# Optimization experiments

Hardware: AMD Instinct MI355X
Metric: run time of the kernel (lower is better)

The kernel has to match this reference:

```python
import jax
import jax.numpy as jnp
from jax import lax
import numpy as np

D_MODEL = 1024
BATCH = 8
SEQ = 4096
DEPTH = 2

A_HEADS = 4
A_DK = 64
A_DV = 64
B_HEADS = 8
B_GROUPS = 2
B_HPG = B_HEADS // B_GROUPS
B_DH = 64
C_HEADS = 4
C_DH = 64
MIX_WIDTH = A_HEADS * A_DV + B_HEADS * B_DH + C_HEADS * C_DH
D_FF = 4 * D_MODEL
ROPE_THETA = 500000.0
ROT_DIM = B_DH // 4
EPS = 1e-6
NEG_BIG = -1e30
POS_BIG = 1e30
TINY = 1e-30
HGRN_CHUNK = 64
CMP_BLOCK = 32
CMP_STRIDE = 16
CMP_HIDDEN = 128
SEL_BLOCK = 64
SEL_TOPK = 16
WINDOW = 512
NSA_QBLOCK = 64
FOX_QBLOCK = 128

IN_SPLIT = (
    A_HEADS * A_DK, A_HEADS * A_DK, A_HEADS * A_DV, A_HEADS * A_DV,
    B_HEADS * B_DH,
    B_GROUPS * B_DH, B_GROUPS * B_DH,
    B_GROUPS * B_DH, B_GROUPS * B_DH,
    B_GROUPS * B_DH, B_GROUPS * B_DH,
    3 * B_HEADS,
    C_HEADS * C_DH, C_HEADS * C_DH, C_HEADS * C_DH, C_HEADS,
)
IN_WIDTH = sum(IN_SPLIT)


def _rmsnorm(x, g):
    xf = x.astype(jnp.float32)
    var = jnp.mean(xf * xf, axis=-1, keepdims=True)
    return xf * lax.rsqrt(var + EPS) * g.astype(jnp.float32)


def _rope_partial(x, pos):
    half = ROT_DIM // 2
    inv_freq = jnp.power(jnp.float32(ROPE_THETA), -jnp.arange(0, ROT_DIM, 2, dtype=jnp.float32) / ROT_DIM)
    ang = pos.astype(jnp.float32)[:, None] * inv_freq[None, :]
    ang = ang.reshape((1, pos.shape[0]) + (1,) * (x.ndim - 3) + (half,))
    cos, sin = jnp.cos(ang), jnp.sin(ang)
    x1 = x[..., :half]
    x2 = x[..., half:ROT_DIM]
    return jnp.concatenate([x1 * cos - x2 * sin, x2 * cos + x1 * sin, x[..., ROT_DIM:]], axis=-1)


def _masked_softmax(logits, mask):
    logits = jnp.where(mask, logits.astype(jnp.float32), NEG_BIG)
    m = jnp.max(logits, axis=-1, keepdims=True)
    p = jnp.where(mask, jnp.exp(logits - m), 0.0)
    return p / jnp.maximum(jnp.sum(p, axis=-1, keepdims=True), TINY)


def _hgrn2(q, f_logit, i_val, g_out, lb, onorm_g):
    bsz, seq = q.shape[0], q.shape[1]
    lb = lb.reshape(A_HEADS, A_DK)
    z = f_logit.astype(jnp.float32).reshape(bsz, seq, A_HEADS, A_DK)
    f = lb + (1.0 - lb) * jax.nn.sigmoid(z)
    log_f = jnp.log(jnp.maximum(f, TINY))
    k = (1.0 - lb) * jax.nn.sigmoid(-z)
    qf = q.astype(jnp.float32).reshape(bsz, seq, A_HEADS, A_DK) * (A_DK ** -0.5)
    v = i_val.astype(jnp.float32).reshape(bsz, seq, A_HEADS, A_DV)
    n_chunks = seq // HGRN_CHUNK

    def to_chunks(t):
        return t.reshape(bsz, n_chunks, HGRN_CHUNK, A_HEADS, -1).transpose(1, 0, 3, 2, 4)

    causal = jnp.tril(jnp.ones((HGRN_CHUNK, HGRN_CHUNK), dtype=bool))

    def step(state, inp):
        qc, kc, vc, gc = inp
        G = jnp.cumsum(gc, axis=2)
        o_inter = jnp.einsum('bhtk,bhkv->bhtv', qc * jnp.exp(G), state)
        diff = G[:, :, :, None, :] - G[:, :, None, :, :]
        decay = jnp.exp(jnp.where(causal[:, :, None], diff, NEG_BIG))
        scores = jnp.einsum('bhtk,bhsk,bhtsk->bhts', qc, kc, decay)
        o_intra = jnp.einsum('bhts,bhsv->bhtv', scores, vc)
        g_last = G[:, :, -1:, :]
        k_dec = kc * jnp.exp(g_last - G)
        state = state * jnp.exp(g_last[:, :, 0, :])[..., None] + jnp.einsum('bhsk,bhsv->bhkv', k_dec, vc)
        return state, o_inter + o_intra

    state0 = jnp.zeros((bsz, A_HEADS, A_DK, A_DV), jnp.float32)
    _, o = lax.scan(step, state0, (to_chunks(qf), to_chunks(k), to_chunks(v), to_chunks(log_f)))
    o = o.transpose(1, 0, 3, 2, 4).reshape(bsz, seq, A_HEADS, A_DV)
    gate = jax.nn.silu(g_out.astype(jnp.float32)).reshape(bsz, seq, A_HEADS, A_DV)
    o = _rmsnorm(o, onorm_g) * gate
    return o.reshape(bsz, seq, A_HEADS * A_DV)


def _nsa(q, k_cmp, v_cmp, k_slc, v_slc, k_win, v_win, gates, qn_g, kn_g, cmp_pos, cmp_w1, cmp_w2):
    bsz, seq = q.shape[0], q.shape[1]
    pos = jnp.arange(seq)
    qh = _rope_partial(_rmsnorm(q.reshape(bsz, seq, B_GROUPS, B_HPG, B_DH), qn_g), pos) * (B_DH ** -0.5)
    ks = _rope_partial(_rmsnorm(k_slc.reshape(bsz, seq, B_GROUPS, B_DH), kn_g), pos)
    kw = _rope_partial(_rmsnorm(k_win.reshape(bsz, seq, B_GROUPS, B_DH), kn_g), pos)
    vs = v_slc.astype(jnp.float32).reshape(bsz, seq, B_GROUPS, B_DH)
    vw = v_win.astype(jnp.float32).reshape(bsz, seq, B_GROUPS, B_DH)

    n_sub = CMP_BLOCK // CMP_STRIDE
    n_cmp = seq // CMP_STRIDE - n_sub + 1

    def compress(t, which):
        sub = t.astype(jnp.float32).reshape(bsz, seq // CMP_STRIDE, CMP_STRIDE, B_GROUPS, B_DH)
        blocks = jnp.concatenate([sub[:, m:m + n_cmp] for m in range(n_sub)], axis=2)
        blocks = blocks + cmp_pos[which][None, None, :, None, :]
        flat = blocks.transpose(0, 1, 3, 2, 4).reshape(bsz, n_cmp, B_GROUPS, CMP_BLOCK * B_DH)
        hidden = jax.nn.gelu(flat @ cmp_w1[which])
        return hidden @ cmp_w2[which]

    cmp_end = jnp.arange(n_cmp) * CMP_STRIDE + CMP_BLOCK - 1
    kc = _rope_partial(_rmsnorm(compress(k_cmp.reshape(bsz, seq, B_GROUPS, B_DH), 0), kn_g), cmp_end)
    vc = compress(v_cmp.reshape(bsz, seq, B_GROUPS, B_DH), 1)

    n_sel = seq // SEL_BLOCK
    ci = np.arange(n_cmp)[:, None]
    sj = np.arange(n_sel)[None, :]
    c_start = ci * CMP_STRIDE
    overlap = jnp.asarray(((c_start <= sj * SEL_BLOCK + SEL_BLOCK - 1)
                           & (c_start + CMP_BLOCK - 1 >= sj * SEL_BLOCK)).astype(np.float32))
    topk = min(SEL_TOPK, n_sel)
    kb = ks.reshape(bsz, n_sel, SEL_BLOCK, B_GROUPS, B_DH).transpose(0, 3, 1, 2, 4)
    vb = vs.reshape(bsz, n_sel, SEL_BLOCK, B_GROUPS, B_DH).transpose(0, 3, 1, 2, 4)
    kw_pad = jnp.pad(kw, ((0, 0), (WINDOW, 0), (0, 0), (0, 0)))
    vw_pad = jnp.pad(vw, ((0, 0), (WINDOW, 0), (0, 0), (0, 0)))
    gate = jax.nn.sigmoid(gates.astype(jnp.float32)).reshape(bsz, seq, 3, B_GROUPS, B_HPG)
    b_idx = jnp.arange(bsz)[:, None, None, None]
    g_idx = jnp.arange(B_GROUPS)[None, :, None, None]
    sel_off = jnp.arange(SEL_BLOCK)
    win_off = jnp.arange(WINDOW + NSA_QBLOCK)
    blk_ids = jnp.arange(n_sel)

    def block_fn(blk):
        q0 = blk * NSA_QBLOCK
        t = q0 + jnp.arange(NSA_QBLOCK)
        qb = lax.dynamic_slice_in_dim(qh, q0, NSA_QBLOCK, axis=1)
        s_c = jnp.einsum('bqghd,bngd->bghqn', qb, kc)
        p_c = _masked_softmax(s_c, cmp_end[None, :] <= t[:, None])
        o_c = jnp.einsum('bghqn,bngd->bqghd', p_c, vc)
        imp = jnp.einsum('bghqn,nj->bgqj', p_c, overlap)
        cur = (t // SEL_BLOCK)[:, None]
        forced = (blk_ids[None, :] == 0) | (blk_ids[None, :] == cur) | (blk_ids[None, :] == cur - 1)
        imp = jnp.where(forced, POS_BIG, imp)
        imp = jnp.where(blk_ids[None, :] * SEL_BLOCK > t[:, None], NEG_BIG, imp)
        vals, idx = lax.top_k(imp, topk)
        k_sel = kb[b_idx, g_idx, idx]
        v_sel = vb[b_idx, g_idx, idx]
        s_s = jnp.einsum('bqghd,bgqkld->bghqkl', qb, k_sel).reshape(bsz, B_GROUPS, B_HPG, NSA_QBLOCK, topk * SEL_BLOCK)
        key_pos = idx[..., None] * SEL_BLOCK + sel_off
        m_s = (key_pos <= t[None, None, :, None, None]) & (vals > NEG_BIG * 0.5)[..., None]
        m_s = m_s.reshape(bsz, B_GROUPS, 1, NSA_QBLOCK, topk * SEL_BLOCK)
        p_s = _masked_softmax(s_s, m_s).reshape(bsz, B_GROUPS, B_HPG, NSA_QBLOCK, topk, SEL_BLOCK)
        o_s = jnp.einsum('bghqkl,bgqkld->bqghd', p_s, v_sel)
        kwb = lax.dynamic_slice_in_dim(kw_pad, q0, WINDOW + NSA_QBLOCK, axis=1)
        vwb = lax.dynamic_slice_in_dim(vw_pad, q0, WINDOW + NSA_QBLOCK, axis=1)
        kpos = q0 - WINDOW + win_off
        m_w = (kpos[None, :] >= 0) & (kpos[None, :] <= t[:, None]) & (kpos[None, :] > t[:, None] - WINDOW)
        s_w = jnp.einsum('bqghd,bkgd->bghqk', qb, kwb)
        p_w = _masked_softmax(s_w, m_w)
        o_w = jnp.einsum('bghqk,bkgd->bqghd', p_w, vwb)
        gb = lax.dynamic_slice_in_dim(gate, q0, NSA_QBLOCK, axis=1)
        return gb[:, :, 0, :, :, None] * o_c + gb[:, :, 1, :, :, None] * o_s + gb[:, :, 2, :, :, None] * o_w

    out = lax.map(block_fn, jnp.arange(seq // NSA_QBLOCK))
    return out.transpose(1, 0, 2, 3, 4, 5).reshape(bsz, seq, B_HEADS * B_DH)


def _fox(q, k, v, f_logit, qn_g, kn_g, fb):
    bsz, seq = q.shape[0], q.shape[1]
    qh = _rmsnorm(q.reshape(bsz, seq, C_HEADS, C_DH), qn_g) * (C_DH ** -0.5)
    kh = _rmsnorm(k.reshape(bsz, seq, C_HEADS, C_DH), kn_g)
    vh = v.astype(jnp.float32).reshape(bsz, seq, C_HEADS, C_DH)
    log_f = jax.nn.log_sigmoid(f_logit.astype(jnp.float32) + fb.astype(jnp.float32))
    c = jnp.cumsum(log_f, axis=1).transpose(0, 2, 1)
    kpos = jnp.arange(seq)

    def block_fn(blk):
        q0 = blk * FOX_QBLOCK
        t = q0 + jnp.arange(FOX_QBLOCK)
        qb = lax.dynamic_slice_in_dim(qh, q0, FOX_QBLOCK, axis=1)
        cq = lax.dynamic_slice_in_dim(c, q0, FOX_QBLOCK, axis=2)
        s = jnp.einsum('bqhd,bkhd->bhqk', qb, kh) + cq[..., None] - c[:, :, None, :]
        p = _masked_softmax(s, kpos[None, :] <= t[:, None])
        return jnp.einsum('bhqk,bkhd->bqhd', p, vh)

    out = lax.map(block_fn, jnp.arange(seq // FOX_QBLOCK))
    return out.transpose(1, 0, 2, 3, 4).reshape(bsz, seq, C_HEADS * C_DH)


def setup_inputs(seed: int = 0) -> dict:
    key = jax.random.key(seed)
    ks = jax.random.split(key, 17)

    def nrm(k, shape, scale):
        return jax.random.normal(k, shape, jnp.float32) * scale

    return {
        'x': nrm(ks[0], (BATCH, SEQ, D_MODEL), 1.0),
        'norm1_g': 1.0 + nrm(ks[1], (DEPTH, D_MODEL), 0.02),
        'w_in': nrm(ks[2], (DEPTH, D_MODEL, IN_WIDTH), D_MODEL ** -0.5),
        'hgrn_lb_logits': nrm(ks[3], (DEPTH, A_HEADS * A_DK), 0.1),
        'hgrn_onorm_g': 1.0 + nrm(ks[4], (DEPTH, A_DV), 0.02),
        'nsa_qn_g': 1.0 + nrm(ks[5], (DEPTH, B_DH), 0.02),
        'nsa_kn_g': 1.0 + nrm(ks[6], (DEPTH, B_DH), 0.02),
        'nsa_cmp_pos': nrm(ks[7], (DEPTH, 2, CMP_BLOCK, B_DH), 0.02),
        'nsa_cmp_w1': nrm(ks[8], (DEPTH, 2, CMP_BLOCK * B_DH, CMP_HIDDEN), (CMP_BLOCK * B_DH) ** -0.5),
# ... rest of the reference not shown
```

## Files before the change

### kernel.hip

```cpp
#include <hip/hip_runtime.h>
#include <hip/hip_cooperative_groups.h>
#include <stdint.h>
#include <cstdio>
namespace cg = cooperative_groups;

#ifndef MULTI_LAUNCH
#define MULTI_LAUNCH 0
#endif

typedef unsigned short bf16_t;
typedef short bf16x8 __attribute__((ext_vector_type(8)));
typedef float f32x4 __attribute__((ext_vector_type(4)));
typedef unsigned long long u64;
typedef __attribute__((address_space(3))) unsigned* ldsp_t;
typedef unsigned u32x16 __attribute__((ext_vector_type(16)));
typedef unsigned u32x8 __attribute__((ext_vector_type(8)));
#define DEVI __device__ __forceinline__

constexpr int T_TOK = 32768, SEQ = 4096, DM = 1024, DFF = 4096;
constexpr int PJ_LD = 3072;
constexpr int NW_IN = 3100, NW_IN_PAD = 3328;
constexpr int NPHASE = 15;

constexpr size_t OFF_WIN = 0;
// ... 445 lines not shown
        for (int i = 0; i < 16; ++i) { Gs[(seg * 16 + i) * 65 + k] = off + gl[i]; KKs[(seg * 16 + i) * 65 + k] = kkv[i]; }
        __syncthreads();
    }
    const int I = w;
    const int tq = 16 * I + l15;
    bf16x8 qt[2], qg[2];
#pragma unroll
    for (int ks = 0; ks < 2; ++ks) {
        float a[8], g8[8];
#pragma unroll
        for (int j = 0; j < 8; ++j) {
            const int k = ks * 32 + quad * 8 + j;
            const float G = Gs[tq * 65 + k], q = Qs[tq * 65 + k];
            const float gref = (I == 0) ? 0.f : Gs[(16 * I - 1) * 65 + k];
            a[j] = q * __expf(G - gref); g8[j] = q * __expf(G);
        }
        qt[ks] = mk8(pk2(a[0], a[1]), pk2(a[2], a[3]), pk2(a[4], a[5]), pk2(a[6], a[7]));
        qg[ks] = mk8(pk2(g8[0], g8[1]), pk2(g8[2], g8[3]), pk2(g8[4], g8[5]), pk2(g8[6], g8[7]));
    }
    f32x4 O[4];
#pragma unroll
    for (int vt = 0; vt < 4; ++vt) O[vt] = (f32x4){0.f, 0.f, 0.f, 0.f};
    const bf16_t* st = (const bf16_t*)(p.ws + OFF_ST) + (size_t)u * 4096;
#pragma unroll
    for (int vt = 0; vt < 4; ++vt)
#pragma unroll
        for (int ks = 0; ks < 2; ++ks) O[vt] = mfma(ld8(st + (vt * 16 + l15) * 64 + ks * 32 + quad * 8), qg[ks], O[vt]);
    const bf16_t* vtp = VT + ((size_t)(h * 8 + b) * 64) * 4096 + c * 64;
    for (int Jp = 0; Jp <= (I >> 1); ++Jp) {
        f32x4 sc[2];
#pragma unroll
        for (int jj = 0; jj < 2; ++jj) {
            const int J = 2 * Jp + jj;
            sc[jj] = (f32x4){0.f, 0.f, 0.f, 0.f};
            if (J <= I) {
                const int s = 16 * J + l15;
#pragma unroll
                for (int ks = 0; ks < 2; ++ks) {
                    float a[8];
#pragma unroll
                    for (int j = 0; j < 8; ++j) {
                        const int k = ks * 32 + quad * 8 + j;
                        const float gref = (I == 0) ? 0.f : Gs[(16 * I - 1) * 65 + k];
                        a[j] = KKs[s * 65 + k] * __expf(gref - Gs[s * 65 + k]);
                    }
                    sc[jj] = mfma(mk8(pk2(a[0], a[1]), pk2(a[2], a[3]), pk2(a[4], a[5]), pk2(a[6], a[7])), qt[ks], sc[jj]);
                }
#pragma unroll
                for (int j = 0; j < 4; ++j) { const int s2 = 16 * J + quad * 4 + j; if (s2 > tq) sc[jj][j] = 0.f; }
            }
        }
        const bf16x8 P = mk8(pk2(sc[0][0], sc[0][1]), pk2(sc[0][2], sc[0][3]), pk2(sc[1][0], sc[1][1]), pk2(sc[1][2], sc[1][3]));
#pragma unroll
        for (int vt = 0; vt < 4; ++vt) {
            const bf16_t* r = vtp + (size_t)(vt * 16 + l15) * 4096 + 32 * Jp + quad * 4;
            O[vt] = mfma(ld4x2(r, r + 16), P, O[vt]);
        }
    }
    float ss = 0.f;
#pragma unroll
    for (int vt = 0; vt < 4; ++vt)
#pragma unroll
        for (int j = 0; j < 4; ++j) ss += O[vt][j] * O[vt][j];
    ss += __shfl_xor(ss, 16); ss += __shfl_xor(ss, 32);
    const float r = rsqrtf(ss * (1.0f / 64.0f) + 1e-6f);
    const size_t token = (size_t)b * 4096 + c * 64 + tq;
    bf16_t* mix = (bf16_t*)(p.ws + OFF_ACT);
#pragma unroll
    for (int vt = 0; vt < 4; ++vt) {
        const int v0 = vt * 16 + quad * 4;
        const float4 og = *(const float4*)(p.onorm_g + L * 64 + v0);
        const uint2 gz = *(const uint2*)(proj + token * PJ_LD + 768 + h * 64 + v0);
        const float g0 = bflo(gz.x), g1 = bfhi(gz.x), g2 = bflo(gz.y), g3 = bfhi(gz.y);
        const float o0 = O[vt][0] * r * og.x * (g0 / (1.0f + __expf(-g0))), o1 = O[vt][1] * r * og.y * (g1 / (1.0f + __expf(-g1)));
        const float o2 = O[vt][2] * r * og.z * (g2 / (1.0f + __expf(-g2))), o3 = O[vt][3] * r * og.w * (g3 / (1.0f + __expf(-g3)));
        uint2 o; o.x = pk2(o0, o1); o.y = pk2(o2, o3);
        *(uint2*)(mix + token * DM + h * 64 + v0) = o;
    }
    __syncthreads();
}

__device__ void compress_unit(const Params& p, int L, int u, char* lds) {
    const int tid = otid(), lane = tid & 63, w = tid >> 6, quad = lane >> 4, l15 = lane & 15;
    const int which = u & 1, g = (u >> 1) & 1, b = (u >> 2) & 7, ntile = u >> 5;
    const bf16_t* proj = (const bf16_t*)(p.ws + OFF_BIG);
    const bf16_t* w1t = (const bf16_t*)(p.ws + OFF_W1T) + (size_t)(L * 2 + which) * 128 * 2048;
    const bf16_t* w2t = (const bf16_t*)(p.ws + OFF_W2T) + (size_t)(L * 2 + which) * 64 * 128;
    const float* cbias = (const float*)(p.ws + OFF_CBIAS) + (L * 2 + which) * 128;
    bf16_t* Hs = (bf16_t*)lds + w * 16 * 136;
    const int nrow = ntile * 64 + w * 16 + l15;
    int tokbase = 16 * nrow; if (tokbase > 4096 - 32) tokbase = 4096 - 32;
    const bf16_t* xa = proj + ((size_t)b * 4096 + tokbase) * PJ_LD + (which ? 1664 : 1536) + g * 64;
    f32x4 acc[8];
#pragma unroll
    for (int i = 0; i < 8; ++i) acc[i] = (f32x4){0.f, 0.f, 0.f, 0.f};
#pragma unroll 2
    for (int kk = 0; kk < 64; ++kk) {
        const int l = kk >> 1, d = (kk & 1) * 32 + quad * 8;
        const bf16x8 a = ld8(xa + (size_t)l * PJ_LD + d);
#pragma unroll
        for (int ni = 0; ni < 8; ++ni) acc[ni] = mfma(a, ld8(w1t + (size_t)(ni * 16 + l15) * 2048 + kk * 32 + quad * 8), acc[ni]);
    }
#pragma unroll
    for (int ni = 0; ni < 8; ++ni) { const float bsv = cbias[ni * 16 + l15];
#pragma unroll
        for (int j = 0; j < 4; ++j) { const float x = acc[ni][j] + bsv;
            const float uu = 0.7978845608028654f * (x + 0.044715f * x * x * x);
            const float th = 1.0f - 2.0f / (1.0f + __expf(2.0f * uu));
            Hs[(quad * 4 + j) * 136 + ni * 16 + l15] = f2bf(0.5f * x * (1.0f + th)); } }
    __syncthreads();
    f32x4 o[4];
#pragma unroll
    for (int i = 0; i < 4; ++i) o[i] = (f32x4){0.f, 0.f, 0.f, 0.f};
#pragma unroll
    for (int ks = 0; ks < 4; ++ks) { const bf16x8 a = *(const bf16x8*)(Hs + l15 * 136 + ks * 32 + quad * 8);
#pragma unroll
        for (int ni = 0; ni < 4; ++ni) o[ni] = mfma(a, ld8(w2t + (size_t)(ni * 16 + l15) * 128 + ks * 32 + quad * 8), o[ni]); }
    const int nb = ntile * 64 + w * 16 + quad * 4;
    if (which == 0) {
        bf16_t* kc = (bf16_t*)(p.ws + OFF_KC) + (size_t)(b * 2 + g) * 256 * 64;
        const float* rope = (const float*)(p.ws + OFF_ROPE);
#pragma unroll
        for (int j = 0; j < 4; ++j) {
            const int n = nb + j;
            float ss = o[0][j] * o[0][j] + o[1][j] * o[1][j] + o[2][j] * o[2][j] + o[3][j] * o[3][j];
            ss += __shfl_xor(ss, 1); ss += __shfl_xor(ss, 2); ss += __shfl_xor(ss, 4); ss += __shfl_xor(ss, 8);
            const float r = rsqrtf(ss * (1.0f / 64.0f) + 1e-6f);
            float v[4];
#pragma unroll
            for (int ni = 0; ni < 4; ++ni) v[ni] = o[ni][j] * r * p.nsa_kn_g[L * 64 + ni * 16 + l15];
            int pos = 16 * n + 31; if (pos > 4095) pos = 4095;
            const float cs = rope[pos * 16 + (l15 & 7)], sn = rope[pos * 16 + 8 + (l15 & 7)];
            const float pp = __shfl_xor(v[0], 8);
            v[0] = (l15 < 8) ? (v[0] * cs - pp * sn) : (v[0] * cs + pp * sn);
#pragma unroll
            for (int ni = 0; ni < 4; ++ni) kc[(size_t)n * 64 + ni * 16 + l15] = (n < 255) ? f2bf(v[ni]) : (bf16_t)0;
        }
    } else {
        bf16_t* vct = (bf16_t*)(p.ws + OFF_VCT) + (size_t)(b * 2 + g) * 64 * 256;
#pragma unroll
        for (int ni = 0; ni < 4; ++ni) {
            float v0 = o[ni][0], v1 = o[ni][1], v2 = o[ni][2], v3 = o[ni][3];
            if (nb + 3 >= 255) v3 = 0.f;
            uint2 ov; ov.x = pk2(v0, v1); ov.y = pk2(v2, v3);
            *(uint2*)(vct + (size_t)(ni * 16 + l15) * 256 + nb) = ov;
        }
    }
    __syncthreads();
}

__device__ void foxc_job(const Params& p, int L, int bh, char* lds) {
    const int tid = otid(), lane = tid & 63, w = tid >> 6, b = bh >> 2, h = bh & 3;
    const float* gates = (const float*)(p.ws + OFF_GATES);
    float* cc = (float*)(p.ws + OFF_FOXC) + (size_t)bh * 4096;
    float* wtot = (float*)lds;
    const float fb = p.fox_fb[L * 4 + h];
    float v[16];
#pragma unroll
    for (int i = 0; i < 16; ++i) v[i] = gates[((size_t)b * 4096 + tid * 16 + i) * 32 + 24 + h] + fb;
    float run = 0.f;
#pragma unroll
    for (int i = 0; i < 16; ++i) { const float x = v[i]; run += (x >= 0.f) ? -log1pf(__expf(-x)) : (x - log1pf(__expf(x))); v[i] = run; }
    float incl = run;
#pragma unroll
    for (int o = 1; o < 64; o <<= 1) { const float t = __shfl_up(incl, o); if (lane >= o) incl += t; }
    if (lane == 63) wtot[w] = incl;
    __syncthreads();
    float pre = incl - run;
#pragma unroll
    for (int s = 0; s < 4; ++s) if (s < w) pre += wtot[s];
#pragma unroll
    for (int i = 0; i < 4; ++i) { const float k2 = 1.4426950408889634f;
        *(float4*)(cc + tid * 16 + i * 4) = make_float4((pre + v[4 * i]) * k2, (pre + v[4 * i + 1]) * k2, (pre + v[4 * i + 2]) * k2, (pre + v[4 * i + 3]) * k2); }
    __syncthreads();
}

constexpr int KV_BUF = 16384;
DEVI void tile_glds(const bf16_t* Kg, int ldk, const bf16_t* Vg, int ldv, char* buf, int tid) {
    const int w = tid >> 6, i = tid & 63;
#pragma unroll
    for (int jj = 0; jj < 2; ++jj) {
        const int j = w * 2 + jj, row = 8 * j + (i >> 3), slot = i & 7;
        const bf16_t* kp = Kg + (size_t)row * ldk + ((slot ^ (row & 7)) << 3);
        const bf16_t* vp = Vg + (size_t)row * ldv + ((slot ^ ((row >> 1) & 7)) << 3);
        __builtin_amdgcn_global_load_lds((const unsigned*)kp, (ldsp_t)(unsigned)(size_t)(buf + j * 1024), 16, 0, 0);
        __builtin_amdgcn_global_load_lds((const unsigned*)vp, (ldsp_t)(unsigned)(size_t)(buf + 8192 + j * 1024), 16, 0, 0);
    }
}
DEVI void lds_kf(const char* buf, int kh, int lane, bf16x8 (&kf)[2][2]) {
    const int quad = lane >> 4, l15 = lane & 15;
#pragma unroll
    for (int t2 = 0; t2 < 2; ++t2)
#pragma unroll
        for (int ks = 0; ks < 2; ++ks) { const int row = kh * 32 + t2 * 16 + l15, ch = ks * 4 + quad; kf[t2][ks] = *(const bf16x8*)(buf + row * 128 + ((ch ^ (row & 7)) << 4)); }
}
DEVI void lds_vf(const char* buf, int kh, int lane, bf16x8 (&vf)[4]) {
    const int quad = lane >> 4, l15 = lane & 15;
#pragma unroll
    for (int dt = 0; dt < 4; ++dt) { const int d = dt * 16 + l15, u0 = kh * 8 + quad, u1 = u0 + 4;
        const uint2 a = *(const uint2*)(buf + 8192 + d * 128 + ((u0 ^ (d & 14)) << 3)), b = *(const uint2*)(buf + 8192 + d * 128 + ((u1 ^ (d & 14)) << 3));
        vf[dt] = mk8(a.x, a.y, b.x, b.y); }
}

template <class MaskF>
DEVI void attn_block64(const char* buf, int kbase, const char* ql, int q0o, int q1o, int qstride, const float* cb, f32x4 (&O)[4][4], float (&m)[4], float (&l)[4], int lane, MaskF maskf) {
    const int quad = lane >> 4;
#pragma unroll
    for (int kh = 0; kh < 2; ++kh) {
        bf16x8 kf[2][2], vf[4];
        lds_kf(buf, kh, lane, kf); lds_vf(buf, kh, lane, vf);
        float ck[8] = {0.f, 0.f, 0.f, 0.f, 0.f, 0.f, 0.f, 0.f};
        if (cb) { const float4 c0 = *(const float4*)(cb + kbase + kh * 32 + quad * 4), c1 = *(const float4*)(cb + kbase + kh * 32 + 16 + quad * 4);
            ck[0] = c0.x; ck[1] = c0.y; ck[2] = c0.z; ck[3] = c0.w; ck[4] = c1.x; ck[5] = c1.y; ck[6] = c1.z; ck[7] = c1.w; }
#pragma unroll
        for (int nt = 0; nt < 4; ++nt) {
            f32x4 s0 = (f32x4){0.f, 0.f, 0.f, 0.f}, s1 = s0;
            { const bf16x8 qa = *(const bf16x8*)(ql + nt * qstride + q0o), qb_ = *(const bf16x8*)(ql + nt * qstride + q1o);
              s0 = mfma(kf[0][0], qa, s0); s1 = mfma(kf[1][0], qa, s1); s0 = mfma(kf[0][1], qb_, s0); s1 = mfma(kf[1][1], qb_, s1); }
            float sv[8]; float mx = -1e30f;
#pragma unroll
            for (int e = 0; e < 8; ++e) { sv[e] = (e < 4) ? s0[e & 3] : s1[e & 3]; const int key = kbase + kh * 32 + (e >> 2) * 16 + quad * 4 + (e & 3);
                const bool ok = maskf(nt, ck[e], key, sv[e]); sv[e] = ok ? sv[e] : -__builtin_huge_valf(); mx = fmaxf(mx, sv[e]); }
            mx = fmaxf(mx, __shfl_xor(mx, 16)); mx = fmaxf(mx, __shfl_xor(mx, 32));
            const float mn = fmaxf(m[nt], mx), alpha = __builtin_amdgcn_exp2f(m[nt] - mn);
            float pv[8]; float rs = 0.f;
#pragma unroll
            for (int e = 0; e < 8; ++e) { pv[e] = __builtin_amdgcn_exp2f(sv[e] - mn); rs += pv[e]; }
            rs += __shfl_xor(rs, 16); rs += __shfl_xor(rs, 32);
            l[nt] = l[nt] * alpha + rs; m[nt] = mn;
// ... 155 lines not shown
#pragma unroll
        for (int dt = 0; dt < 4; ++dt)
#pragma unroll
            for (int nt = 0; nt < 4; ++nt) O[dt][nt] = (f32x4){0.f, 0.f, 0.f, 0.f};
        const u64 tiles = uni & ((blk == 63) ? ~0ull : ((2ull << blk) - 1ull));
        attn_stream(tiles, proj + (size_t)b * 4096 * PJ_LD + 1792 + g * 64, PJ_LD, VT + ((size_t)((4 + g) * 8 + b) * 64) * 4096, 4096, kvbuf, 0, 63, ql, q0o, q1o, qstride, nullptr, O, m, l, tid, lane,
                    [&](int nt, float ckv, int key, int jb, float& s) { return (((sm >> jb) & 1ull) != 0) && (key <= tq); });
        const float4 gv = *(const float4*)(gates + token * 32 + 1 * 8 + g * 4);
        const float sc[4] = {gv.x / fmaxf(l[0], 1e-30f), gv.y / fmaxf(l[1], 1e-30f), gv.z / fmaxf(l[2], 1e-30f), gv.w / fmaxf(l[3], 1e-30f)};
        attn_store2(mix, token0, 0, mixcol, 64, O, sc, lane, true);
    }
    {
#pragma unroll
        for (int nt = 0; nt < 4; ++nt) { m[nt] = -1e30f; l[nt] = 0.f; }
#pragma unroll
        for (int dt = 0; dt < 4; ++dt)
#pragma unroll
            for (int nt = 0; nt < 4; ++nt) O[dt][nt] = (f32x4){0.f, 0.f, 0.f, 0.f};
        const int jlo = blk > 8 ? blk - 8 : 0;
        const u64 upto = (blk == 63) ? ~0ull : ((2ull << blk) - 1ull);
        const u64 tiles = upto & ~((1ull << jlo) - 1ull);
        attn_stream(tiles, proj + (size_t)b * 4096 * PJ_LD + 2048 + g * 64, PJ_LD, VT + ((size_t)((6 + g) * 8 + b) * 64) * 4096, 4096, kvbuf, 0, 63, ql, q0o, q1o, qstride, nullptr, O, m, l, tid, lane,
                    [&](int nt, float ckv, int key, int jb, float& s) { return (key <= tq) && (key + 512 > tq); });
        const float4 gv = *(const float4*)(gates + token * 32 + 2 * 8 + g * 4);
        const float sc[4] = {gv.x / fmaxf(l[0], 1e-30f), gv.y / fmaxf(l[1], 1e-30f), gv.z / fmaxf(l[2], 1e-30f), gv.w / fmaxf(l[3], 1e-30f)};
        attn_store2(mix, token0, 0, mixcol, 64, O, sc, lane, true);
    }
    __syncthreads();
}

__device__ void fox_unit(const Params& p, int L, int b, int h, int qb, char* lds) {
    const int tid = otid(), lane = tid & 63, w = tid >> 6, quad = lane >> 4, l15 = lane & 15;
    const bf16_t* proj = (const bf16_t*)(p.ws + OFF_BIG); const bf16_t* VT = (const bf16_t*)(p.ws + OFF_BIG + OFF_VT_IN_BIG);
    bf16_t* mix = (bf16_t*)(p.ws + OFF_ACT);
    const float* cc = (const float*)(p.ws + OFF_FOXC) + (size_t)(b * 4 + h) * 4096;
    const int q0 = qb * 256 + w * 64; const size_t token0 = (size_t)b * 4096 + q0;
    int tq[4]; float cq[4];
#pragma unroll
    for (int nt = 0; nt < 4; ++nt) { tq[nt] = q0 + nt * 16 + l15; cq[nt] = cc[tq[nt]]; }
    char* Qs = lds + 32768;
#pragma unroll
    for (int t = 0; t < 8; ++t) { const int idx = t * 64 + lane, rr = idx >> 3, c = idx & 7;
        const uint4 v = *(const uint4*)(proj + (token0 + rr) * PJ_LD + 2304 + h * 64 + c * 8);
        *(uint4*)(Qs + (w * 64 + rr) * 128 + ((c ^ (rr & 7)) << 4)) = v; }
    const char* ql = Qs + (w * 64 + l15) * 128; const int q0o = ((quad) ^ (l15 & 7)) << 4, q1o = ((4 + quad) ^ (l15 & 7)) << 4; const int qstride = 2048;
    __syncthreads();
    f32x4 O[4][4]; float m[4], l[4];
#pragma unroll
    for (int nt = 0; nt < 4; ++nt) { m[nt] = -1e30f; l[nt] = 0.f; }
#pragma unroll
    for (int dt = 0; dt < 4; ++dt)
#pragma unroll
        for (int nt = 0; nt < 4; ++nt) O[dt][nt] = (f32x4){0.f, 0.f, 0.f, 0.f};
    const int jmax = qb * 4 + 3;
    int jlo_w, jlo_b;
    { const float cq0 = cc[q0]; int lo = 0, hi = qb * 4 + w;
      while (lo < hi) { const int mid = (lo + hi) >> 1; if (cq0 - cc[mid * 64 + 63] >= -202.f) hi = mid; else lo = mid + 1; }
      jlo_w = lo; }
    { const float cq0 = cc[qb * 256]; int lo = 0, hi = qb * 4;
      while (lo < hi) { const int mid = (lo + hi) >> 1; if (cq0 - cc[mid * 64 + 63] >= -202.f) hi = mid; else lo = mid + 1; }
      jlo_b = lo; }
    const u64 tiles = ((jmax == 63) ? ~0ull : ((2ull << jmax) - 1ull)) & ~((1ull << jlo_b) - 1ull);
    attn_stream(tiles, proj + (size_t)b * 4096 * PJ_LD + 2560 + h * 64, PJ_LD, VT + ((size_t)((8 + h) * 8 + b) * 64) * 4096, 4096, lds, jlo_w, qb * 4 + w, ql, q0o, q1o, qstride, cc, O, m, l, tid, lane,
                [&](int nt, float ckv, int key, int jb, float& s) { s += cq[nt] - ckv; return key <= tq[nt]; });
    float sc[4];
#pragma unroll
    for (int nt = 0; nt < 4; ++nt) sc[nt] = 1.0f / fmaxf(l[nt], 1e-30f);
    attn_store2(mix, token0, 16, 768 + h * 64, 0, O, sc, lane, false);
}

__device__ void mixA_phase(const Params& p, int L, char* lds);
DEVI int next_unit(const Params& p, int idx, char* lds) {
    int* slot = (int*)(lds + LDS_BYTES - 16);
    const unsigned g = blockIdx.x & 7u;
    unsigned* ctr = (unsigned*)(p.ws + OFF_XBAR) + 10240 + (idx * 8 + (int)g) * 64;
    __syncthreads();
    if (otid() == 0) *slot = (int)(g + 8u * atomicAdd(ctr, 1u));
    __syncthreads();
    return *slot;
}
__device__ void mixA_phase(const Params& p, int L, char* lds) {
#pragma unroll 1
    for (;;) {
        const int job = next_unit(p, L * 4 + 3, lds); if (job >= 160 + 512) break;
        if (job < 128) compress_unit(p, L, job, lds);
        else if (job < 160) foxc_job(p, L, job - 128, lds);
        else {
#pragma unroll 1
            for (int u = (job - 160) * 4; u < (job - 160) * 4 + 4; ++u) hgrn_a_unit(p, L, u, lds);
        }
    }
}
__device__ void mixB_phase(const Params& p, int L, char* lds) {
#pragma unroll 1
    for (;;) { const int f = next_unit(p, L * 4 + 0, lds); if (f >= 512) break; const int qb = 15 - (f >> 5), bh = f & 31; fox_unit(p, L, bh >> 2, bh & 3, qb, lds); }
#pragma unroll 1
    for (;;) { const int n = next_unit(p, L * 4 + 1, lds); if (n >= 1024) break; const int blk = 63 - (n >> 4), bg = n & 15; nsa_unit(p, L, bg >> 1, bg & 1, blk, lds); }
#pragma unroll 1
    for (;;) { const int c = next_unit(p, L * 4 + 2, lds); if (c >= 1024) break;
#pragma unroll 1
        for (int u = c * 2; u < c * 2 + 2; ++u) hgrn_c_unit(p, L, u, lds); }
}


#define XB_TMO      128
#define XB_XCNT(j)  (256  + 64 * (j))
#define XB_XSUB(j)  (1280 + 64 * (j))
#define XB_XGEN(j)  (2304 + 64 * (j))
#define XB_TOP      3328
#define XB_TOPGEN   3392
#define XCD_BAR_WORDS 3456
#define XB_SPIN_CAP (1u << 18)
#define LAS __attribute__((address_space(3)))
DEVI unsigned xb_ld(unsigned* p)              { return __hip_atomic_load(p, __ATOMIC_RELAXED, __HIP_MEMORY_SCOPE_AGENT); }
DEVI unsigned xb_add(unsigned* p, unsigned v) { return __hip_atomic_fetch_add(p, v, __ATOMIC_RELAXED, __HIP_MEMORY_SCOPE_AGENT); }
DEVI unsigned xb_xcc_id() { return (unsigned)__builtin_amdgcn_s_getreg((3 << 11) | 20) & 0xFu; }
#define XB_SPIN(cond, bar) do { unsigned _sp = 0; while (cond) { __builtin_amdgcn_s_sleep(1); \
    if ((++_sp & 255u) == 0u) { if (xb_ld(&(bar)[XB_TMO])) break; if (_sp > XB_SPIN_CAP) { atomicAdd(&(bar)[XB_TMO], 1u); break; } } } } while (0)
struct XcdBarrier { unsigned* bar; unsigned x; volatile LAS unsigned* st; };
DEVI XcdBarrier xcd_barrier_post(unsigned* bar, volatile LAS unsigned* st) {
    XcdBarrier b; b.bar = bar; b.x = xb_xcc_id(); b.st = st;
    if (threadIdx.x == 0) (void)xb_add(&bar[XB_XCNT(b.x)], 1u);
    return b;
}
DEVI void xcd_barrier_complete(unsigned* bar, unsigned x, unsigned& nloc, unsigned& nx) {
    const unsigned G = gridDim.x * gridDim.y * gridDim.z;
    unsigned sum, cnt, mine, sp = 0u;
    for (;;) {
        sum = 0u; cnt = 0u; mine = 0u;
#pragma unroll
        for (unsigned j = 0; j < 16; ++j) { const unsigned c = xb_ld(&bar[XB_XCNT(j)]); sum += c; cnt += (c > 0u) ? 1u : 0u; mine = (j == x) ? c : mine; }
        if (sum == G) break;
        __builtin_amdgcn_s_sleep(1);
        if ((++sp & 255u) == 0u) { if (xb_ld(&bar[XB_TMO])) break; if (sp > XB_SPIN_CAP) { atomicAdd(&bar[XB_TMO], 1u); break; } }
    }
    nloc = mine > 0u ? mine : 1u; nx = cnt > 0u ? cnt : 1u;
}
DEVI void xcd_barrier(const XcdBarrier& b) {
    __builtin_amdgcn_fence(__ATOMIC_RELEASE, "agent");
    asm volatile("s_waitcnt vmcnt(0)" ::: "memory");
    __syncthreads();
    if (threadIdx.x == 0) {
        unsigned* bar = b.bar;
        __builtin_amdgcn_s_waitcnt(0);
        unsigned nloc = b.st[0], nx = b.st[1];
        if (nloc == 0u) { xcd_barrier_complete(bar, b.x, nloc, nx); b.st[0] = nloc; b.st[1] = nx; }
        const unsigned old = xb_add(&bar[XB_XSUB(b.x)], 1u);
        const unsigned gen = old / nloc;
        if (old + 1u == (gen + 1u) * nloc) {
            __builtin_amdgcn_fence(__ATOMIC_RELEASE, "agent");
            asm volatile("s_waitcnt vmcnt(0)" ::: "memory");
            const unsigned og = xb_add(&bar[XB_TOP], 1u);
            const unsigned tg = og / nx;
            if (og + 1u == (tg + 1u) * nx) xb_add(&bar[XB_TOPGEN], 1u);
            else XB_SPIN(xb_ld(&bar[XB_TOPGEN]) == tg, bar);
            __builtin_amdgcn_fence(__ATOMIC_ACQUIRE, "agent");
            xb_add(&bar[XB_XGEN(b.x)], 1u);
            asm volatile("s_waitcnt vmcnt(0)" ::: "memory");
        } else {
            XB_SPIN(xb_ld(&bar[XB_XGEN(b.x)]) == gen, bar);
            __builtin_amdgcn_fence(__ATOMIC_ACQUIRE, "agent");
            asm volatile("s_waitcnt vmcnt(0)" ::: "memory");
        }
    }
    __syncthreads();
    __builtin_amdgcn_fence(__ATOMIC_ACQUIRE, "agent");
    asm volatile("s_waitcnt vmcnt(0)" ::: "memory");
}

__device__ void run_phase(const Params& p, int ph, char* lds) {
    if (ph == 0) { prep_phase(p, lds); return; }
    const int L = (ph - 1) / 7, s = (ph - 1) % 7;
// ... 75 lines not shown
```

Baseline: 4.636 ms.

## Split compress unit K-reduction across warps with LDS reduction

The NSA compression MLP work is split differently. Each unit now handles 16 compressed rows, and the four warps each take a quarter of the 2048-long K dimension. Partial sums are reduced through LDS, after which the GELU, second matmul and norm/rope epilogue run cooperatively across the block. This quadruples the number of compress jobs (128 to 512), giving more parallel work in the mixA phase, at the cost of extra LDS traffic and synchronisation, and each W1 tile is reused over fewer rows.

```diff
diff --git a/kernel.hip b/kernel.hip
--- a/kernel.hip
+++ b/kernel.hip
@@ -551,69 +551,84 @@
 
 __device__ void compress_unit(const Params& p, int L, int u, char* lds) {
     const int tid = otid(), lane = tid & 63, w = tid >> 6, quad = lane >> 4, l15 = lane & 15;
-    const int which = u & 1, g = (u >> 1) & 1, b = (u >> 2) & 7, ntile = u >> 5;
+    const int which = u & 1, g = (u >> 1) & 1, b = (u >> 2) & 7, rt = u >> 5;
     const bf16_t* proj = (const bf16_t*)(p.ws + OFF_BIG);
     const bf16_t* w1t = (const bf16_t*)(p.ws + OFF_W1T) + (size_t)(L * 2 + which) * 128 * 2048;
     const bf16_t* w2t = (const bf16_t*)(p.ws + OFF_W2T) + (size_t)(L * 2 + which) * 64 * 128;
     const float* cbias = (const float*)(p.ws + OFF_CBIAS) + (L * 2 + which) * 128;
-    bf16_t* Hs = (bf16_t*)lds + w * 16 * 136;
-    const int nrow = ntile * 64 + w * 16 + l15;
+    float* red = (float*)lds;
+    bf16_t* Hs = (bf16_t*)(lds + 32768);
+    float* outb = (float*)(lds + 40960);
+    const int nrow = rt * 16 + l15;
     int tokbase = 16 * nrow; if (tokbase > 4096 - 32) tokbase = 4096 - 32;
     const bf16_t* xa = proj + ((size_t)b * 4096 + tokbase) * PJ_LD + (which ? 1664 : 1536) + g * 64;
     f32x4 acc[8];
 #pragma unroll
     for (int i = 0; i < 8; ++i) acc[i] = (f32x4){0.f, 0.f, 0.f, 0.f};
 #pragma unroll 2
-    for (int kk = 0; kk < 64; ++kk) {
-        const int l = kk >> 1, d = (kk & 1) * 32 + quad * 8;
+    for (int kq = 0; kq < 16; ++kq) {
+        const int kk = w * 16 + kq, l = kk >> 1, d = (kk & 1) * 32 + quad * 8;
         const bf16x8 a = ld8(xa + (size_t)l * PJ_LD + d);
 #pragma unroll
         for (int ni = 0; ni < 8; ++ni) acc[ni] = mfma(a, ld8(w1t + (size_t)(ni * 16 + l15) * 2048 + kk * 32 + quad * 8), acc[ni]);
     }
 #pragma unroll
-    for (int ni = 0; ni < 8; ++ni) { const float bsv = cbias[ni * 16 + l15];
-#pragma unroll
-        for (int j = 0; j < 4; ++j) { const float x = acc[ni][j] + bsv;
-            const float uu = 0.7978845608028654f * (x + 0.044715f * x * x * x);
-            const float th = 1.0f - 2.0f / (1.0f + __expf(2.0f * uu));
-            Hs[(quad * 4 + j) * 136 + ni * 16 + l15] = f2bf(0.5f * x * (1.0f + th)); } }
-    __syncthreads();
-    f32x4 o[4];
-#pragma unroll
-    for (int i = 0; i < 4; ++i) o[i] = (f32x4){0.f, 0.f, 0.f, 0.f};
-#pragma unroll
-    for (int ks = 0; ks < 4; ++ks) { const bf16x8 a = *(const bf16x8*)(Hs + l15 * 136 + ks * 32 + quad * 8);
-#pragma unroll
-        for (int ni = 0; ni < 4; ++ni) o[ni] = mfma(a, ld8(w2t + (size_t)(ni * 16 + l15) * 128 + ks * 32 + quad * 8), o[ni]); }
-    const int nb = ntile * 64 + w * 16 + quad * 4;
+    for (int ni = 0; ni < 8; ++ni)
+#pragma unroll
+        for (int j = 0; j < 4; ++j) red[(w * 16 + quad * 4 + j) * 128 + ni * 16 + l15] = acc[ni][j];
+    __syncthreads();
+    {
+        const int row = tid >> 4, c0 = (tid & 15) * 8;
+        float x[8];
+#pragma unroll
+        for (int i = 0; i < 8; ++i) x[i] = cbias[c0 + i];
+#pragma unroll
+        for (int ww = 0; ww < 4; ++ww) { const float4 a0 = *(const float4*)(red + (ww * 16 + row) * 128 + c0), a1 = *(const float4*)(red + (ww * 16 + row) * 128 + c0 + 4);
+            x[0] += a0.x; x[1] += a0.y; x[2] += a0.z; x[3] += a0.w; x[4] += a1.x; x[5] += a1.y; x[6] += a1.z; x[7] += a1.w; }
+        unsigned pk[4];
+#pragma unroll
+        for (int i = 0; i < 4; ++i) { float y[2];
+#pragma unroll
+            for (int t = 0; t < 2; ++t) { const float xv = x[2 * i + t]; const float uu = 0.7978845608028654f * (xv + 0.044715f * xv * xv * xv);
+                const float th = 1.0f - 2.0f / (1.0f + __expf(2.0f * uu)); y[t] = 0.5f * xv * (1.0f + th); }
+            pk[i] = pk2(y[0], y[1]); }
+        *(uint4*)(Hs + row * 136 + c0) = make_uint4(pk[0], pk[1], pk[2], pk[3]);
+    }
+    __syncthreads();
+    {
+        f32x4 o = (f32x4){0.f, 0.f, 0.f, 0.f};
+#pragma unroll
+        for (int ks = 0; ks < 4; ++ks) o = mfma(*(const bf16x8*)(Hs + l15 * 136 + ks * 32 + quad * 8), ld8(w2t + (size_t)(w * 16 + l15) * 128 + ks * 32 + quad * 8), o);
+#pragma unroll
+        for (int j = 0; j < 4; ++j) outb[(quad * 4 + j) * 64 + w * 16 + l15] = o[j];
+    }
+    __syncthreads();
     if (which == 0) {
         bf16_t* kc = (bf16_t*)(p.ws + OFF_KC) + (size_t)(b * 2 + g) * 256 * 64;
         const float* rope = (const float*)(p.ws + OFF_ROPE);
-#pragma unroll
-        for (int j = 0; j < 4; ++j) {
-            const int n = nb + j;
-            float ss = o[0][j] * o[0][j] + o[1][j] * o[1][j] + o[2][j] * o[2][j] + o[3][j] * o[3][j];
-            ss += __shfl_xor(ss, 1); ss += __shfl_xor(ss, 2); ss += __shfl_xor(ss, 4); ss += __shfl_xor(ss, 8);
-            const float r = rsqrtf(ss * (1.0f / 64.0f) + 1e-6f);
-            float v[4];
-#pragma unroll
-            for (int ni = 0; ni < 4; ++ni) v[ni] = o[ni][j] * r * p.nsa_kn_g[L * 64 + ni * 16 + l15];
-            int pos = 16 * n + 31; if (pos > 4095) pos = 4095;
-            const float cs = rope[pos * 16 + (l15 & 7)], sn = rope[pos * 16 + 8 + (l15 & 7)];
-            const float pp = __shfl_xor(v[0], 8);
-            v[0] = (l15 < 8) ? (v[0] * cs - pp * sn) : (v[0] * cs + pp * sn);
-#pragma unroll
-            for (int ni = 0; ni < 4; ++ni) kc[(size_t)n * 64 + ni * 16 + l15] = (n < 255) ? f2bf(v[ni]) : (bf16_t)0;
-        }
+        const int row = tid >> 4, c4 = tid & 15, n = rt * 16 + row;
+        const float4 xv = *(const float4*)(outb + row * 64 + c4 * 4);
+        float ss = (xv.x * xv.x + xv.y * xv.y) + (xv.z * xv.z + xv.w * xv.w);
+        ss += __shfl_xor(ss, 1); ss += __shfl_xor(ss, 2); ss += __shfl_xor(ss, 4); ss += __shfl_xor(ss, 8);
+        const float r = rsqrtf(ss * (1.0f / 64.0f) + 1e-6f);
+        const float4 gg = *(const float4*)(p.nsa_kn_g + L * 64 + c4 * 4);
+        float v[4] = {xv.x * r * gg.x, xv.y * r * gg.y, xv.z * r * gg.z, xv.w * r * gg.w};
+        int pos = 16 * n + 31; if (pos > 4095) pos = 4095;
+        const float4 cs = *(const float4*)(rope + pos * 16 + (c4 & 1) * 4), sn = *(const float4*)(rope + pos * 16 + 8 + (c4 & 1) * 4);
+        const float csv[4] = {cs.x, cs.y, cs.z, cs.w}, snv[4] = {sn.x, sn.y, sn.z, sn.w};
+#pragma unroll
+        for (int i = 0; i < 4; ++i) { const float pp = __shfl_xor(v[i], 2);
+            if (c4 < 4) v[i] = (c4 < 2) ? (v[i] * csv[i] - pp * snv[i]) : (v[i] * csv[i] + pp * snv[i]); }
+        uint2 ov; ov.x = pk2(v[0], v[1]); ov.y = pk2(v[2], v[3]);
+        if (n >= 255) { ov.x = 0u; ov.y = 0u; }
+        *(uint2*)(kc + (size_t)n * 64 + c4 * 4) = ov;
     } else {
         bf16_t* vct = (bf16_t*)(p.ws + OFF_VCT) + (size_t)(b * 2 + g) * 64 * 256;
-#pragma unroll
-        for (int ni = 0; ni < 4; ++ni) {
-            float v0 = o[ni][0], v1 = o[ni][1], v2 = o[ni][2], v3 = o[ni][3];
-            if (nb + 3 >= 255) v3 = 0.f;
-            uint2 ov; ov.x = pk2(v0, v1); ov.y = pk2(v2, v3);
-            *(uint2*)(vct + (size_t)(ni * 16 + l15) * 256 + nb) = ov;
-        }
+        const int d = tid >> 2, r0 = (tid & 3) * 4, nb = rt * 16 + r0;
+        float v0 = outb[(r0 + 0) * 64 + d], v1 = outb[(r0 + 1) * 64 + d], v2 = outb[(r0 + 2) * 64 + d], v3 = outb[(r0 + 3) * 64 + d];
+        if (nb + 3 >= 255) v3 = 0.f;
+        uint2 ov; ov.x = pk2(v0, v1); ov.y = pk2(v2, v3);
+        *(uint2*)(vct + (size_t)d * 256 + nb) = ov;
     }
     __syncthreads();
 }
@@ -935,12 +950,12 @@
 __device__ void mixA_phase(const Params& p, int L, char* lds) {
 #pragma unroll 1
     for (;;) {
-        const int job = next_unit(p, L * 4 + 3, lds); if (job >= 160 + 512) break;
-        if (job < 128) compress_unit(p, L, job, lds);
-        else if (job < 160) foxc_job(p, L, job - 128, lds);
+        const int job = next_unit(p, L * 4 + 3, lds); if (job >= 544 + 512) break;
+        if (job < 512) compress_unit(p, L, job, lds);
+        else if (job < 544) foxc_job(p, L, job - 512, lds);
         else {
 #pragma unroll 1
-            for (int u = (job - 160) * 4; u < (job - 160) * 4 + 4; ++u) hgrn_a_unit(p, L, u, lds);
+            for (int u = (job - 544) * 4; u < (job - 544) * 4 + 4; ++u) hgrn_a_unit(p, L, u, lds);
         }
     }
 }
```

New measurement: 4.572 ms. Within noise of the previous version (-1.4%).
